# Kernel optimization log

Measured on AMD Instinct MI355X. Metric: run time of the kernel, lower is better.

## Reference

```python
import math
import jax, jax.numpy as jnp
from jax import lax
import numpy as np


D_MODEL = 1024
BATCH = 8
SEQ = 4096
DEPTH = 2

GRID_W = 64
CTX_LEN = 256
N_MIXERS = 4
GROUP_WIDTH = D_MODEL // N_MIXERS
MIX_WIDTH = N_MIXERS * GROUP_WIDTH
Q_BLOCK = 128
CHUNK = 128
ROPE_THETA = 10000.0
NORM_EPS = 1e-6
FFN_RES = 0.5
D_FF = ((8 * D_MODEL // 3 + 127) // 128) * 128
N_MOD = 9

A_HEADS = 4
A_V_DIM = GROUP_WIDTH // A_HEADS
A_QK_DIM = A_V_DIM // 2
B_HEADS = 4
B_KV_HEADS = 2
B_HEAD_DIM = GROUP_WIDTH // B_HEADS
C_GROUPS = 4
C_GROUP_DIM = GROUP_WIDTH // C_GROUPS
D_HEADS = 4
D_V_DIM = GROUP_WIDTH // D_HEADS
D_NOPE_DIM = D_V_DIM
D_ROPE_DIM = D_V_DIM // 2
D_Q_RANK = D_MODEL // 4
D_KV_RANK = D_MODEL // 8

IN_SIZES = (A_HEADS * 2 * A_QK_DIM, A_HEADS * 2 * A_QK_DIM, A_HEADS * A_V_DIM,
            B_HEADS * B_HEAD_DIM, B_KV_HEADS * B_HEAD_DIM, B_KV_HEADS * B_HEAD_DIM,
            GROUP_WIDTH, GROUP_WIDTH,
            D_Q_RANK, D_KV_RANK, D_ROPE_DIM)
IN_WIDTH = (2 * A_HEADS * 2 * A_QK_DIM + A_HEADS * A_V_DIM + B_HEADS * B_HEAD_DIM
            + 2 * B_KV_HEADS * B_HEAD_DIM + 2 * GROUP_WIDTH + D_Q_RANK + D_KV_RANK + D_ROPE_DIM)


def rms_norm(x, g):
    xf = x.astype(jnp.float32)
    y = xf * lax.rsqrt(jnp.mean(xf * xf, axis=-1, keepdims=True) + NORM_EPS)
    return (y * g.astype(jnp.float32)).astype(x.dtype)


def layer_norm(x, g, b):
    xf = x.astype(jnp.float32)
    mu = jnp.mean(xf, axis=-1, keepdims=True)
    xc = xf - mu
    y = xc * lax.rsqrt(jnp.mean(xc * xc, axis=-1, keepdims=True) + NORM_EPS)
    return (y * g.astype(jnp.float32) + b.astype(jnp.float32)).astype(x.dtype)


def split_cols(p, sizes):
    idx = [int(i) for i in np.cumsum(sizes)[:-1]]
    return jnp.split(p, idx, axis=-1)


def swiglu(h, w1, w2):
    g, u = jnp.split(h @ w1, 2, axis=-1)
    return (jax.nn.silu(g) * u) @ w2


def lambda_init(layer_idx):
    return 0.8 - 0.6 * math.exp(-0.3 * layer_idx)


def axial_rope_tables(n_rows, rot_dim):
    rows = jnp.repeat(jnp.arange(n_rows, dtype=jnp.float32), GRID_W)
    cols = jnp.tile(jnp.arange(GRID_W, dtype=jnp.float32), n_rows)
    axis_dim = rot_dim // 2
    inv_freq = ROPE_THETA ** (-jnp.arange(0, axis_dim, 2, dtype=jnp.float32) / axis_dim)
    ang_r = rows[:, None] * inv_freq[None, :]
    ang_c = cols[:, None] * inv_freq[None, :]
    return (jnp.cos(ang_r), jnp.sin(ang_r), jnp.cos(ang_c), jnp.sin(ang_c))


def apply_rope_axis(x, cos, sin):
    half = x.shape[-1] // 2
    shp = (1, x.shape[1]) + (1,) * (x.ndim - 3) + (half,)
    cos = cos.reshape(shp)
    sin = sin.reshape(shp)
    xf = x.astype(jnp.float32)
    x1, x2 = xf[..., :half], xf[..., half:]
    return jnp.concatenate([x1 * cos - x2 * sin, x2 * cos + x1 * sin], axis=-1).astype(x.dtype)


def apply_rope_2d(x, tabs):
    cr, sr, cc, sc = tabs
    a = x.shape[-1] // 2
    return jnp.concatenate([apply_rope_axis(x[..., :a], cr, sr),
                            apply_rope_axis(x[..., a:], cc, sc)], axis=-1)


def sweep_query_blocks(fn, q):
    b, s = q.shape[:2]
    nb = s // Q_BLOCK
    qb = jnp.moveaxis(q.reshape((b, nb, Q_BLOCK) + q.shape[2:]), 1, 0)
    out = jnp.moveaxis(lax.map(fn, qb), 0, 1)
    return out.reshape((b, s) + out.shape[3:])


def diff_core(q, k, v, lam, scale):
    s = jnp.einsum('bqhmd,bkhmd->bhmqk', q, k).astype(jnp.float32) * scale
    p = jax.nn.softmax(s, axis=-1)
    w = p[:, :, 0] - lam * p[:, :, 1]
    return jnp.einsum('bhqk,bkhd->bqhd', w.astype(v.dtype), v)


def gqa_core(q, k, v, scale):
    s = jnp.einsum('bqhgd,bkhd->bhgqk', q, k).astype(jnp.float32) * scale
    p = jax.nn.softmax(s, axis=-1).astype(v.dtype)
    return jnp.einsum('bhgqk,bkhd->bqhgd', p, v)


def diff_attention_group(pc, pl, lam_vecs, g_subln, lam_init, rope, need_ctx):
    def heads(q, k, v):
        b, s = q.shape[:2]
        return (q.reshape(b, s, A_HEADS, 2, A_QK_DIM), k.reshape(b, s, A_HEADS, 2, A_QK_DIM),
                v.reshape(b, s, A_HEADS, A_V_DIM))
    qc, kc, vc = heads(*pc)
    ql, kl, vl = heads(*pl)
    ql = apply_rope_2d(ql, rope)
    kl = apply_rope_2d(kl, rope)
    lv = lam_vecs.astype(jnp.float32)
    lam = jnp.exp(jnp.sum(lv[0] * lv[1])) - jnp.exp(jnp.sum(lv[2] * lv[3])) + lam_init
    scale = A_QK_DIM ** -0.5
    k_all = jnp.concatenate([kc, kl], axis=1)
    v_all = jnp.concatenate([vc, vl], axis=1)
    o_lat = sweep_query_blocks(lambda qb: diff_core(qb, k_all, v_all, lam, scale), ql)

    def finish(o):
        b, s = o.shape[:2]
        return (rms_norm(o, g_subln) * (1.0 - lam_init)).reshape(b, s, A_HEADS * A_V_DIM)
    o_ctx = finish(diff_core(qc, kc, vc, lam, scale)) if need_ctx else None
    return o_ctx, finish(o_lat)


def gqa_group(pc, pl, g_qn, g_kn, rope, need_ctx):
    def heads(q, k, v):
        b, s = q.shape[:2]
        q = rms_norm(q.reshape(b, s, B_HEADS, B_HEAD_DIM), g_qn)
        k = rms_norm(k.reshape(b, s, B_KV_HEADS, B_HEAD_DIM), g_kn)
        return q, k, v.reshape(b, s, B_KV_HEADS, B_HEAD_DIM)
    qc, kc, vc = heads(*pc)
    ql, kl, vl = heads(*pl)
    ql = apply_rope_2d(ql, rope)
    kl = apply_rope_2d(kl, rope)
    n_rep = B_HEADS // B_KV_HEADS

    def group(q):
        return q.reshape(q.shape[:2] + (B_KV_HEADS, n_rep, B_HEAD_DIM))

    def flat(o):
        return o.reshape(o.shape[:2] + (B_HEADS * B_HEAD_DIM,))
    scale = B_HEAD_DIM ** -0.5
    k_all = jnp.concatenate([kc, kl], axis=1)
    v_all = jnp.concatenate([vc, vl], axis=1)
    o_lat = sweep_query_blocks(lambda qb: gqa_core(qb, k_all, v_all, scale), group(ql))
    o_ctx = flat(gqa_core(group(qc), kc, vc, scale)) if need_ctx else None
    return o_ctx, flat(o_lat)


def chunk_gmlp(u, v, w_sp, b_sp, ln_g, ln_b):
    u = jax.nn.gelu(u)
    v = layer_norm(jax.nn.gelu(v), ln_g, ln_b)
    b, s, _ = v.shape
    vr = v.reshape(b, s // CHUNK, CHUNK, C_GROUPS, C_GROUP_DIM)
    mixed = jnp.einsum('gpq,bnqgc->bnpgc', w_sp, vr) + b_sp.T[None, None, :, :, None]
    return u * mixed.reshape(b, s, C_GROUPS * C_GROUP_DIM)


def mla_group(pc, pl, g_qa, w_uq, g_kva, w_ukv, rope, need_ctx):
    def expand(cq, ckv, kr):
        b, s = cq.shape[:2]
        q = (rms_norm(cq, g_qa) @ w_uq).reshape(b, s, D_HEADS, D_NOPE_DIM + D_ROPE_DIM)
        kv = (rms_norm(ckv, g_kva) @ w_ukv).reshape(b, s, D_HEADS, D_NOPE_DIM + D_V_DIM)
        return (q[..., :D_NOPE_DIM], q[..., D_NOPE_DIM:], kv[..., :D_NOPE_DIM],
                kv[..., D_NOPE_DIM:], kr[:, :, None, :])

    def assemble(qn, qr, kn, kr):
        q = jnp.concatenate([qn, qr], axis=-1)[:, :, :, None, :]
        k = jnp.concatenate([kn, jnp.broadcast_to(kr, kn.shape[:3] + (D_ROPE_DIM,))], axis=-1)
        return q, k
    qn_c, qr_c, kn_c, v_c, kr_c = expand(*pc)
    qn_l, qr_l, kn_l, v_l, kr_l = expand(*pl)
    qr_l = apply_rope_2d(qr_l, rope)
    kr_l = apply_rope_2d(kr_l, rope)
    q_c, k_c = assemble(qn_c, qr_c, kn_c, kr_c)
    q_l, k_l = assemble(qn_l, qr_l, kn_l, kr_l)
    scale = (D_NOPE_DIM + D_ROPE_DIM) ** -0.5

    def flat(o):
        return o.reshape(o.shape[:2] + (D_HEADS * D_V_DIM,))
    k_all = jnp.concatenate([k_c, k_l], axis=1)
    v_all = jnp.concatenate([v_c, v_l], axis=1)
    o_lat = sweep_query_blocks(lambda qb: gqa_core(qb, k_all, v_all, scale), q_l)
    o_ctx = flat(gqa_core(q_c, k_c, v_c, scale)) if need_ctx else None
    return o_ctx, flat(o_lat)


def trunk_layer(x_ctx, x_lat, mod_ctx, mod_lat, params, ropes, lam_init, need_ctx):
    (g_pre, g_post, w_ffn1_in, w_ffn1_out, w_ffn2_in, w_ffn2_out, w_in, w_out,
     lam_vecs, g_subln, g_qnorm, g_knorm, w_spatial, b_spatial, ln_g, ln_b,
     g_q_a, w_uq, g_kv_a, w_ukv) = params
    rope_a, rope_b, rope_d = ropes

    def mod(m, i):
        return m[:, i, None, :]

    def pre(xs, m, j):
        return rms_norm(xs, g_pre[j]) * (1.0 + mod(m, 3 * j + 1)) + mod(m, 3 * j)

    def post(xs, y, m, j, w):
        return xs + w * mod(m, 3 * j + 2) * rms_norm(y, g_post[j])

    x_ctx = post(x_ctx, swiglu(pre(x_ctx, mod_ctx, 0), w_ffn1_in, w_ffn1_out), mod_ctx, 0, FFN_RES)
    x_lat = post(x_lat, swiglu(pre(x_lat, mod_lat, 0), w_ffn1_in, w_ffn1_out), mod_lat, 0, FFN_RES)

    pc = split_cols(pre(x_ctx, mod_ctx, 1) @ w_in, IN_SIZES)
    pl = split_cols(pre(x_lat, mod_lat, 1) @ w_in, IN_SIZES)
    a_c, a_l = diff_attention_group(pc[0:3], pl[0:3], lam_vecs, g_subln, lam_init, rope_a, need_ctx)
    b_c, b_l = gqa_group(pc[3:6], pl[3:6], g_qnorm, g_knorm, rope_b, need_ctx)
    c_l = chunk_gmlp(pl[6], pl[7], w_spatial, b_spatial, ln_g, ln_b)
    d_c, d_l = mla_group(pc[8:11], pl[8:11], g_q_a, w_uq, g_kv_a, w_ukv, rope_d, need_ctx)
    y_lat = jnp.concatenate([a_l, b_l, c_l, d_l], axis=-1) @ w_out
    x_lat = post(x_lat, y_lat, mod_lat, 1, 1.0)

    x_lat = post(x_lat, swiglu(pre(x_lat, mod_lat, 2), w_ffn2_in, w_ffn2_out), mod_lat, 2, FFN_RES)

    if need_ctx:
        c_c = chunk_gmlp(pc[6], pc[7], w_spatial, b_spatial, ln_g, ln_b)
        y_ctx = jnp.concatenate([a_c, b_c, c_c, d_c], axis=-1) @ w_out
        x_ctx = post(x_ctx, y_ctx, mod_ctx, 1, 1.0)
        x_ctx = post(x_ctx, swiglu(pre(x_ctx, mod_ctx, 2), w_ffn2_in, w_ffn2_out), mod_ctx, 2, FFN_RES)
    return x_ctx, x_lat


def setup_inputs(seed: int = 0) -> dict:
    key = jax.random.key(seed)
    ks = jax.random.split(key, 26)
    f32 = jnp.float32
    L = DEPTH

    def nrm(k, shape, s):
        return jax.random.normal(k, shape, f32) * s

    def gain(k, shape):
        return 1.0 + 0.05 * jax.random.normal(k, shape, f32)
    return {
# ... rest of the reference not shown
```

## Files before the change

### kernel.hip

```cpp
#include <hip/hip_runtime.h>
#include <hip/hip_cooperative_groups.h>
#include <stdint.h>
#include <cstdio>
namespace cg = cooperative_groups;

#ifndef MULTI_LAUNCH
#define MULTI_LAUNCH 0
#endif

typedef unsigned short bf16_t;
using bf16x8 = __attribute__((ext_vector_type(8))) short;
using f32x16 = __attribute__((ext_vector_type(16))) float;
using u32x4 = __attribute__((ext_vector_type(4))) unsigned;
using u32x2 = __attribute__((ext_vector_type(2))) unsigned;

#define DI __device__ __forceinline__
#define MFMA32(a, b, c) __builtin_amdgcn_mfma_f32_32x32x16_bf16((a), (b), (c), 0, 0, 0)

constexpr int NT = 4352;
constexpr int NB = 8;
constexpr int MROWS = NB * NT;
constexpr int DM = 1024;
constexpr int DFF = 2816;
constexpr int NIN = 2304;
// ... 544 lines not shown
  G8_STAGE(G8_SA(0, 0), A, ga0, ga1, lda, 0, 0);
  G8_STAGE(G8_SB(0, 1), Bt, gb0, gb1, ldb, 128, 0);
  G8_STAGE(G8_SA(0, 1), A, ga0, ga1, lda, 128, 0);
  if (wr == 1) G8_BAR;
  G8_WAIT_V(4); G8_BAR;
  G8_STAGE(G8_SB(1, 0), Bt, gb0, gb1, ldb, 0, 1);
  G8_STAGE(G8_SA(1, 0), A, ga0, ga1, lda, 0, 1);
  G8_STAGE(G8_SB(1, 1), Bt, gb0, gb1, ldb, 128, 1);
  G8_WAIT_V(6); G8_BAR;
#pragma unroll 1
  for (int t = 0; t < nt - 2; t += 2) {
    G8_LDB(B0, 0, 0); G8_SCHED; G8_LDA(At, 0, 0); G8_STAGE(G8_SA(1, 1), A, ga0, ga1, lda, 128, t + 1);
    G8_WAIT_L(8); G8_BAR; G8_WAIT_L(0); G8_MMA(0, 0, At, B0); G8_BAR; G8_SCHED;
    G8_LDB(B1, 0, 1); G8_STAGE(G8_SB(0, 0), Bt, gb0, gb1, ldb, 0, t + 2);
    G8_BAR; G8_WAIT_L(0); G8_MMA(0, 1, At, B1); G8_BAR;
    G8_LDA(At, 0, 1); G8_STAGE(G8_SA(0, 0), A, ga0, ga1, lda, 0, t + 2);
    G8_BAR; G8_WAIT_L(0); G8_MMA(1, 0, At, B0); G8_BAR; G8_SCHED;
    G8_STAGE(G8_SB(0, 1), Bt, gb0, gb1, ldb, 128, t + 2);
    G8_WAIT_V(6); G8_BAR; G8_MMA(1, 1, At, B1); G8_BAR;
    G8_LDB(B0, 1, 0); G8_SCHED; G8_LDA(At, 1, 0); G8_STAGE(G8_SA(0, 1), A, ga0, ga1, lda, 128, t + 2);
    G8_WAIT_L(8); G8_BAR; G8_WAIT_L(0); G8_MMA(0, 0, At, B0); G8_BAR; G8_SCHED;
    G8_LDB(B1, 1, 1); G8_STAGE(G8_SB(1, 0), Bt, gb0, gb1, ldb, 0, t + 3);
    G8_BAR; G8_WAIT_L(0); G8_MMA(0, 1, At, B1); G8_BAR;
    G8_LDA(At, 1, 1); G8_STAGE(G8_SA(1, 0), A, ga0, ga1, lda, 0, t + 3);
    G8_BAR; G8_WAIT_L(0); G8_MMA(1, 0, At, B0); G8_BAR; G8_SCHED;
    G8_STAGE(G8_SB(1, 1), Bt, gb0, gb1, ldb, 128, t + 3);
    G8_WAIT_V(6); G8_BAR; G8_MMA(1, 1, At, B1); G8_BAR;
  }
  {
    G8_LDB(B0, 0, 0); G8_LDA(At, 0, 0); G8_STAGE(G8_SA(1, 1), A, ga0, ga1, lda, 128, nt - 1);
    G8_BAR; G8_WAIT_L(0); G8_MMA(0, 0, At, B0); G8_BAR;
    G8_LDB(B1, 0, 1); G8_BAR; G8_WAIT_L(0); G8_MMA(0, 1, At, B1); G8_BAR;
    G8_LDA(At, 0, 1); G8_WAIT_V(4); G8_BAR; G8_WAIT_L(0); G8_MMA(1, 0, At, B0); G8_MMA(1, 1, At, B1); G8_BAR;
  }
  {
    G8_LDB(B0, 1, 0); G8_LDA(At, 1, 0); G8_WAIT_V(2); G8_BAR; G8_WAIT_L(0); G8_MMA(0, 0, At, B0); G8_BAR;
    G8_LDB(B1, 1, 1); G8_WAIT_V(0); G8_BAR; G8_WAIT_L(0); G8_MMA(0, 1, At, B1); G8_BAR;
    G8_LDA(At, 1, 1); G8_BAR; G8_WAIT_L(0); G8_MMA(1, 0, At, B0); G8_MMA(1, 1, At, B1); G8_BAR;
  }
  if (wr == 0) G8_BAR;
}

DI void gemm8_tile(const Params& p, char* smem_g, int mode, const bf16_t* A, int lda, const bf16_t* Bt, int K, int rt,
                   int ct) {
  f32x4 acc[2][2][4][2];
  const int row0 = rt * 256, col0 = ct * 256;
  gemm8_mainloop(A + (size_t)row0 * lda, lda, Bt + (size_t)col0 * K, K, K,
                 (__attribute__((address_space(3))) char*)smem_g, acc);
  const int tid = otid();
  const int wid = tid >> 6, lane = tid & 63, wr = wid >> 2, wc = wid & 3, fr = lane & 15, fq = lane >> 4;
  const int b = row0 / NT;
  const int rw = row0 + wr * 64 + fq * 4;
  if (mode == EPI_SWIGLU) {
    bf16_t* act = p.r1;
#pragma unroll
    for (int ai = 0; ai < 2; ++ai)
#pragma unroll
      for (int m = 0; m < 4; ++m)
#pragma unroll
        for (int n = 0; n < 2; ++n)
#pragma unroll
          for (int j = 0; j < 4; ++j) {
            float g = acc[ai][0][m][n][j], u = acc[ai][1][m][n][j];
            act[(size_t)(rw + ai * 128 + m * 16 + j) * DFF + ct * 128 + wc * 32 + n * 16 + fr] = f2bf(silu(g) * u);
          }
  } else if (mode == EPI_Y) {
    bf16_t* y = p.r2;
#pragma unroll
    for (int ai = 0; ai < 2; ++ai)
#pragma unroll
      for (int bj = 0; bj < 2; ++bj)
#pragma unroll
        for (int m = 0; m < 4; ++m)
#pragma unroll
          for (int n = 0; n < 2; ++n)
#pragma unroll
            for (int j = 0; j < 4; ++j)
              y[(size_t)(rw + ai * 128 + m * 16 + j) * DM + col0 + bj * 128 + wc * 32 + n * 16 + fr] =
                  f2bf(acc[ai][bj][m][n][j]);
  } else {
    const int tw16 = row0 - b * NT + wr * 64 + (((fq & 1) << 1) | (fq >> 1)) * 4;
#pragma unroll
    for (int bj = 0; bj < 2; ++bj) {
      const int cb = col0 + bj * 128 + wc * 32;
      const bool isAv = (cb >= 512 && cb < 768);
      const bool isBv = (cb >= 1152 && cb < 1280);
      if (isAv || isBv) {
        bf16_t* vt;
        if (isAv) vt = p.r2 + VAT_OFF + (size_t)((b * 4 + (cb - 512) / 64) * 64 + (cb & 32)) * NT;
        else vt = p.r2 + VBT_OFF + (size_t)((b * 2 + (cb - 1152) / 64) * 64 + (cb & 32)) * NT;
#pragma unroll
        for (int ai = 0; ai < 2; ++ai)
#pragma unroll
          for (int m = 0; m < 4; ++m)
#pragma unroll
            for (int n = 0; n < 2; ++n) {
              u32x2 o;
              o[0] = pack2(acc[ai][bj][m][n][0], acc[ai][bj][m][n][1]);
              o[1] = pack2(acc[ai][bj][m][n][2], acc[ai][bj][m][n][3]);
              *(u32x2*)(vt + (size_t)(n * 16 + fr) * NT + tw16 + ai * 128 + m * 16) = o;
            }
      } else {
        bf16_t* pp = p.r1;
#pragma unroll
        for (int ai = 0; ai < 2; ++ai)
#pragma unroll
          for (int m = 0; m < 4; ++m)
#pragma unroll
            for (int n = 0; n < 2; ++n)
#pragma unroll
              for (int j = 0; j < 4; ++j)
                pp[(size_t)(rw + ai * 128 + m * 16 + j) * NIN + cb + n * 16 + fr] = f2bf(acc[ai][bj][m][n][j]);
      }
    }
  }
}

DI int xcd_vb(int bid, int nblk) {
  if (nblk & 7) return bid;
  return (bid & 7) * (nblk >> 3) + (bid >> 3);
}

DI void phase_gemm(const Params& p, char* smem, int bid, int nblk, int mode, int layer, const bf16_t* A, int lda,
                           const bf16_t* Bt, int K, int nct, bool lat_only) {
  const int nrt = lat_only ? 128 : 136;
  const int total = nrt * nct;
  for (int t = xcd_vb(bid, nblk); t < total; t += nblk) {
    int rti = t / nct, ct = t - rti * nct;
    int rt = lat_only ? lat_tile(rti) : rti;
    gemm8_tile(p, smem, mode, A, lda, Bt, K, rt, ct);
  }
}

DI void phase_rowprep(const Params& p, int bid, int nblk, int l) {
  const int tid = otid(); const int lane = tid & 63, w = tid >> 6;
  const int gw = bid * 8 + w, nw = nblk * 8;
  const float* __restrict__ ropeAc = p.rope;
  const float* __restrict__ ropeAs = p.rope + 512;
  const float* __restrict__ ropeBc = p.rope + 1024;
  const float* __restrict__ ropeBs = p.rope + 2048;
  const float gqn = p.g_qnorm[l * 64 + lane], gkn = p.g_knorm[l * 64 + lane];
  float lng[4], lnb[4], gqa[4], gkva[2];
#pragma unroll
  for (int i = 0; i < 4; ++i) {
    lng[i] = p.ln_g[l * 256 + i * 64 + lane];
    lnb[i] = p.ln_b[l * 256 + i * 64 + lane];
    gqa[i] = p.g_q_a[l * 256 + i * 64 + lane];
  }
  gkva[0] = p.g_kv_a[l * 128 + lane];
  gkva[1] = p.g_kv_a[l * 128 + 64 + lane];
  const float scaleA = 0.17677669529663687f * LOG2E;
  const float scaleB = 0.125f * LOG2E;
  bf16_t* __restrict__ qkv = p.r2;
  for (int R = gw; R < MROWS; R += nw) {
    const int b = R / NT, t = R - b * NT;
    const bool isctx = t < 256;
    const int pos = t - 256;
    const int prow = pos >> 6, pcol = pos & 63;
    bf16_t* P = p.r1 + (size_t)R * NIN;
    float va[8], vb[6], vc[8], vd[6], vkr;
#pragma unroll
    for (int i = 0; i < 8; ++i) va[i] = bf2f(P[i * 64 + lane]);
#pragma unroll
    for (int i = 0; i < 6; ++i) vb[i] = bf2f(P[768 + i * 64 + lane]);
#pragma unroll
    for (int i = 0; i < 8; ++i) vc[i] = bf2f(P[1280 + i * 64 + lane]);
#pragma unroll
    for (int i = 0; i < 6; ++i) vd[i] = bf2f(P[1792 + i * 64 + lane]);
    vkr = bf2f(P[2176 + (lane & 31)]);
    {
      const int d = lane & 31;
      const int pa = (d & 16) ? pcol : prow;
      float cs = 1.f, sn = 0.f;
      if (!isctx) { cs = ropeAc[pa * 8 + (d & 7)]; sn = ropeAs[pa * 8 + (d & 7)]; }
      const float sg = (d & 8) ? sn : -sn;
#pragma unroll
      for (int i = 0; i < 4; ++i) {
        const int hm = (i * 64 + lane) >> 5;
        float vq = va[i], vk = va[4 + i];
        float pq = __shfl_xor(vq, 8), pk = __shfl_xor(vk, 8);
        vq = vq * cs + sg * pq;
        vk = vk * cs + sg * pk;
        size_t o = ((size_t)(b * 8 + hm) * NT + t) * 32 + d;
        qkv[QA_OFF + o] = f2bf(vq * scaleA);
        qkv[KA_OFF + o] = f2bf(vk);
      }
    }
    {
      const int d = lane;
      const int pa = (d & 32) ? pcol : prow;
      float cs = 1.f, sn = 0.f;
      if (!isctx) { cs = ropeBc[pa * 16 + (d & 15)]; sn = ropeBs[pa * 16 + (d & 15)]; }
      const float sg = (d & 16) ? sn : -sn;
      float ss[6];
#pragma unroll
      for (int i = 0; i < 6; ++i) ss[i] = vb[i] * vb[i];
#pragma unroll
      for (int o = 32; o >= 1; o >>= 1)
#pragma unroll
        for (int i = 0; i < 6; ++i) ss[i] += __shfl_xor(ss[i], o);
#pragma unroll
      for (int i = 0; i < 6; ++i) {
        float v = vb[i] * rsqrtf(ss[i] * (1.f / 64.f) + EPS) * (i < 4 ? gqn : gkn);
        float pr = __shfl_xor(v, 16);
        v = v * cs + sg * pr;
        if (i < 4) qkv[QB_OFF + ((size_t)(b * 4 + i) * NT + t) * 64 + d] = f2bf(v * scaleB);
        else qkv[KB_OFF + ((size_t)(b * 2 + (i - 4)) * NT + t) * 64 + d] = f2bf(v);
      }
    }
    {
      float s1 = 0.f, sq = 0.f, skv = 0.f;
#pragma unroll
      for (int i = 0; i < 4; ++i) {
        vc[i] = gelu_tanh(vc[i]);
        vc[4 + i] = gelu_tanh(vc[4 + i]);
        s1 += vc[4 + i];
        sq += vd[i] * vd[i];
      }
      skv = vd[4] * vd[4] + vd[5] * vd[5];
#pragma unroll
      for (int o = 32; o >= 1; o >>= 1) {
        s1 += __shfl_xor(s1, o);
        sq += __shfl_xor(sq, o);
        skv += __shfl_xor(skv, o);
      }
      const float mu = s1 * (1.f / 256.f);
      float s2 = 0.f;
#pragma unroll
      for (int i = 0; i < 4; ++i) { vc[4 + i] -= mu; s2 += vc[4 + i] * vc[4 + i]; }
      s2 = wave_sum(s2);
      const float rln = rsqrtf(s2 * (1.f / 256.f) + EPS);
      const float rq = rsqrtf(sq * (1.f / 256.f) + EPS);
      const float rkv = rsqrtf(skv * (1.f / 128.f) + EPS);
#pragma unroll
      for (int i = 0; i < 4; ++i) {
        P[1280 + i * 64 + lane] = f2bf(vc[i]);
        P[1536 + i * 64 + lane] = f2bf(vc[4 + i] * rln * lng[i] + lnb[i]);
        P[1792 + i * 64 + lane] = f2bf(vd[i] * rq * gqa[i]);
      }
      P[2048 + lane] = f2bf(vd[4] * rkv * gkva[0]);
      P[2048 + 64 + lane] = f2bf(vd[5] * rkv * gkva[1]);
    }
    {
      const int d = lane & 31;
      float kr = vkr;
      float pr = __shfl_xor(kr, 8);
      if (!isctx) {
        const int pa = (d & 16) ? pcol : prow;
        kr = kr * ropeAc[pa * 8 + (d & 7)] + ((d & 8) ? pr : -pr) * ropeAs[pa * 8 + (d & 7)];
      }
      if (lane < 32) {
        const bf16_t kb = f2bf(kr);
#pragma unroll
        for (int hd = 0; hd < 4; ++hd) qkv[KD_OFF + ((size_t)(b * 4 + hd) * NT + t) * 96 + 64 + d] = kb;
      }
    }
  }
}

DI void gmlp_item(const Params& p, char* smem, int l, int ch, int g) {
  const int tid = otid(), lane = tid & 63, w = tid >> 6, r = lane & 31, hh = lane >> 5;
  const int R0 = ch * 128;
  bf16_t* vT = (bf16_t*)smem;
#pragma unroll
  for (int u = 0; u < 2; ++u) {
    const int cid = tid + u * NTHREADS;
    const int q = cid >> 3, cc = cid & 7;
    u32x4 v = *(const u32x4*)(p.r1 + (size_t)(R0 + q) * NIN + 1536 + g * 64 + cc * 8);
#pragma unroll
    for (int j = 0; j < 4; ++j) {
      vT[(cc * 8 + 2 * j) * 136 + q] = (bf16_t)(v[j] & 0xffffu);
      vT[(cc * 8 + 2 * j + 1) * 136 + q] = (bf16_t)(v[j] >> 16);
    }
  }
  __syncthreads();
  const int wp = w >> 1, wc = w & 1;
  const bf16_t* wsp = p.wts + (size_t)l * LAYER_W + OFF_WSP + (size_t)g * 16384;
  f32x16 acc;
#pragma unroll
  for (int e = 0; e < 16; ++e) acc[e] = 0.f;
#pragma unroll
  for (int ks = 0; ks < 8; ++ks) {
    bf16x8 a = *(const bf16x8*)(wsp + (wp * 32 + r) * 128 + ks * 16 + hh * 8);
    bf16x8 bb = *(const bf16x8*)(vT + (wc * 32 + r) * 136 + ks * 16 + hh * 8);
    acc = MFMA32(a, bb, acc);
  }
  const int c = g * 64 + wc * 32 + r;
#pragma unroll
  for (int e = 0; e < 16; ++e) {
    const int pp = wp * 32 + crow(e, hh);
    const float u = bf2f(p.r1[(size_t)(R0 + pp) * NIN + 1280 + c]);
    const float mixed = acc[e] + p.b_spatial[(size_t)l * 512 + g * 128 + pp];
    p.h[(size_t)(R0 + pp) * DM + 512 + c] = f2bf(u * mixed);
  }
  __syncthreads();
}

DI void phase_dexp_gmlp(const Params& p, char* smem, int bid, int nblk, int l) {
  const bool lat_only = (l == 1);
  const bf16_t* wl = p.wts + (size_t)l * LAYER_W;
  const int nch = lat_only ? 256 : 272;
  const int total = 272 + 272 + nch * 4;
  for (int t = xcd_vb(bid, nblk); t < total; t += nblk) {
    if (t < 272) {
      gemm_tile(p, smem, EPI_UQ, l, p.r1 + 1792, NIN, wl + OFF_WUQ, 256, t >> 1, t & 1);
    } else if (t < 544) {
      int u = t - 272;
      gemm_tile(p, smem, EPI_UKV, l, p.r1 + 2048, NIN, wl + OFF_WUKV, 128, u >> 1, u & 1);
    } else {
      int u = t - 544;
      int ci = u >> 2, g = u & 3;
      int ch = lat_only ? ((ci >> 5) * 34 + 2 + (ci & 31)) : ci;
      gmlp_item(p, smem, l, ch, g);
    }
  }
}

template <int CPR>
DI int kswz(int c, int row) {
  if (CPR == 4) return c ^ ((row >> 2) & 3);
  if (CPR == 8) return c ^ ((row >> 1) & 7);
  return (c & 12) | ((c & 3) ^ ((row >> 2) & 3));
}

template <int DQK, int NMAP>
DI void attn_item(const bf16_t* __restrict__ Qb, const bf16_t* __restrict__ Kb, const bf16_t* __restrict__ Vt,
                  int q0, int nkeys, bf16_t* __restrict__ outp, char* smem_g, float lam, float post_scale,
                  const float* __restrict__ g_subln) {
  typedef __attribute__((address_space(3))) char lchar;
  lchar* smem = (lchar*)smem_g;
  constexpr int CPR = DQK / 8;
  constexpr int KMAPB = 64 * CPR * 16;
  constexpr int KBYTES = NMAP * KMAPB;
  constexpr int STAGE = KBYTES + 8192;
  constexpr int NS = 5;
  constexpr int NKS = KBYTES / 16;
  constexpr int GK = (NKS + NTHREADS - 1) / NTHREADS;
  constexpr int KK = DQK / 16;
  constexpr float THR = 6.0f;
  const int tid = otid();
  const int lane = tid & 63, w = tid >> 6, r = lane & 31, hh = lane >> 5;

  asm volatile("s_waitcnt vmcnt(0)" ::: "memory");
  __builtin_amdgcn_s_barrier();
  asm volatile("" ::: "memory");

  bf16x8 qf[NMAP][KK];
  {
    const int qrow = q0 + w * 32 + r;
#pragma unroll
    for (int m = 0; m < NMAP; ++m)
#pragma unroll
      for (int kk = 0; kk < KK; ++kk)
        qf[m][kk] = *(const bf16x8*)(Qb + (size_t)m * NT * DQK + (size_t)qrow * DQK + kk * 16 + hh * 8);
  }
  const bf16_t* ksrc[GK];
  int kslot[GK];
#pragma unroll
  for (int u = 0; u < GK; ++u) {
    int sl = tid + u * NTHREADS;
    if (sl >= NKS) sl = tid;
    const int m = sl / (64 * CPR), rem = sl % (64 * CPR), row = rem / CPR, cp = rem % CPR;
    const int c = kswz<CPR>(cp, row);
    ksrc[u] = Kb + (size_t)m * NT * DQK + (size_t)row * DQK + c * 8;
    kslot[u] = sl * 16;
  }
  const int vrow = tid >> 3, vcp = tid & 7;
  const bf16_t* vsrc = Vt + (size_t)vrow * NT + ((vcp ^ ((vrow >> 1) & 7)) * 8);
  const int vslot = KBYTES + tid * 16;
  const int nt = nkeys >> 6;

#define ATT_ISSUE(tile, stoff)                                                                                    \
  do {                                                                                                            \
    const int _tl = (tile) < nt ? (tile) : nt - 1;                                                                \
    lchar* _st = smem + (stoff);                                                                                  \
    _Pragma("unroll") for (int u = 0; u < GK; ++u) __builtin_amdgcn_global_load_lds(                              \
        (const unsigned*)(ksrc[u] + (size_t)_tl * 64 * DQK), (lds_u32*)(_st + kslot[u]), 16, 0, 0);                \
    __builtin_amdgcn_global_load_lds((const unsigned*)(vsrc + _tl * 64), (lds_u32*)(_st + vslot), 16, 0, 0);      \
  } while (0)
#define ATT_WAITG()                                                    \
  do {                                                                 \
    if (GK == 1) asm volatile("s_waitcnt vmcnt(2)" ::: "memory");      \
    else asm volatile("s_waitcnt vmcnt(3)" ::: "memory");              \
  } while (0)

  f32x16 O[NMAP][2];
  float mrun[NMAP], lrun[NMAP];
#pragma unroll
  for (int m = 0; m < NMAP; ++m) {
    mrun[m] = 0.f;
    lrun[m] = 0.f;
#pragma unroll
    for (int d = 0; d < 2; ++d)
#pragma unroll
      for (int e = 0; e < 16; ++e) O[m][d][e] = 0.f;
  }
  const int kq = (r >> 2) & 3, k8 = (r >> 1) & 7;
  const int koff = r * (CPR * 16), voff = r * 128;

#define ATT_QK(Sx, so, m, base)                                                                          \
  do {                                                                                                   \
    _Pragma("unroll") for (int t2 = 0; t2 < 2; ++t2) {                                                   \
      _Pragma("unroll") for (int e = 0; e < 16; ++e) Sx[t2][e] = -(base);                                \
      _Pragma("unroll") for (int kk = 0; kk < KK; ++kk) {                                                \
        const int c = kk * 2 + hh;                                                                       \
        const int cp = (CPR == 8) ? (c ^ k8) : ((c & 12) | ((c & 3) ^ kq));                              \
        bf16x8 a = *(const bf16x8*)(smem + (so) + (m) * KMAPB + t2 * 32 * (CPR * 16) + koff + cp * 16);  \
        Sx[t2] = MFMA32(a, qf[m][kk], Sx[t2]);                                                           \
      }                                                                                                  \
    }                                                                                                    \
  } while (0)
#define ATT_PV(Px, so, m)                                                                                \
// ... 4 lines not shown
      bf16x8 vf = *(const bf16x8*)(smem + (so) + KBYTES + d * 32 * 128 + voff + ((c ^ k8) * 16));        \
      O[m][d] = MFMA32(vf, Px[t2][s2], O[m][d]);                                                         \
    }                                                                                                    \
  } while (0)
#define ATT_SOFTMAX(Sx, sbase, Px, m, first)                                                             \
  do {                                                                                                   \
    float mx = fmaxf(Sx[0][0], Sx[1][0]);                                                                \
    _Pragma("unroll") for (int e = 1; e < 16; ++e) mx = max3f(mx, Sx[0][e], Sx[1][e]);                   \
    mx = fmaxf(mx, __shfl_xor(mx, 32));                                                                  \
    const float drift = mrun[m] - (sbase);                                                               \
    const float mxr = mx - drift;                                                                        \
    const bool up = (first) || (mxr > THR);                                                              \
    if (__builtin_amdgcn_ballot_w64(up || (drift != 0.f)) != 0ull) {                                     \
      const float sh = up ? mxr : 0.f;                                                                   \
      const float alpha = (first) ? 1.f : __builtin_amdgcn_exp2f(-sh);                                   \
      mrun[m] += sh;                                                                                     \
      lrun[m] *= alpha;                                                                                  \
      _Pragma("unroll") for (int d = 0; d < 2; ++d) _Pragma("unroll") for (int e = 0; e < 16; ++e)       \
          O[m][d][e] *= alpha;                                                                           \
      const float tot = drift + sh;                                                                      \
      _Pragma("unroll") for (int t2 = 0; t2 < 2; ++t2) _Pragma("unroll") for (int e = 0; e < 16; ++e)    \
          Sx[t2][e] -= tot;                                                                              \
    }                                                                                                    \
    float sum = 0.f;                                                                                     \
    _Pragma("unroll") for (int t2 = 0; t2 < 2; ++t2) _Pragma("unroll") for (int e = 0; e < 16; ++e) {    \
      float pv = __builtin_amdgcn_exp2f(Sx[t2][e]);                                                      \
      Sx[t2][e] = pv;                                                                                    \
      sum += pv;                                                                                         \
    }                                                                                                    \
    lrun[m] += sum;                                                                                      \
    _Pragma("unroll") for (int t2 = 0; t2 < 2; ++t2) _Pragma("unroll") for (int s2 = 0; s2 < 2; ++s2) {  \
      u32x4 pk;                                                                                          \
      _Pragma("unroll") for (int j = 0; j < 4; ++j)                                                      \
          pk[j] = pack2(Sx[t2][8 * s2 + 2 * j], Sx[t2][8 * s2 + 2 * j + 1]);                             \
      Px[t2][s2] = __builtin_bit_cast(bf16x8, pk);                                                       \
    }                                                                                                    \
  } while (0)

  f32x16 Sa[2], Sb[2];
  bf16x8 Pa[2][2], Pb[2][2];
  float basea = 0.f, baseb = 0.f;
#pragma unroll
  for (int t2 = 0; t2 < 2; ++t2)
#pragma unroll
    for (int s2 = 0; s2 < 2; ++s2) {
      u32x4 z = {0u, 0u, 0u, 0u};
      Pa[t2][s2] = __builtin_bit_cast(bf16x8, z);
      Pb[t2][s2] = __builtin_bit_cast(bf16x8, z);
    }
  ATT_ISSUE(0, 0);
  ATT_ISSUE(1, STAGE);
  ATT_ISSUE(2, 2 * STAGE);
  if (GK == 1) asm volatile("s_waitcnt vmcnt(4)" ::: "memory");
  else asm volatile("s_waitcnt vmcnt(6)" ::: "memory");
  __builtin_amdgcn_s_barrier();
  asm volatile("" ::: "memory");
  ATT_QK(Sa, 0, 0, 0.f);
  int sp = 0, sc = 0, sn = STAGE, si = 3 * STAGE;
#define ATT_ADV()                                         \
  do {                                                    \
    sp = sc; sc = sn;                                     \
    sn = (sn + STAGE == NS * STAGE) ? 0 : sn + STAGE;     \
    si = (si + STAGE == NS * STAGE) ? 0 : si + STAGE;     \
  } while (0)
  if (NMAP == 2) {
#pragma unroll 1
    for (int j = 0; j < nt; ++j) {
      ATT_WAITG();
      __builtin_amdgcn_s_barrier();
      asm volatile("" ::: "memory");
      ATT_ISSUE(j + 3, si);
      baseb = mrun[NMAP - 1];
      ATT_QK(Sb, sc, NMAP - 1, baseb);
      ATT_PV(Pb, sp, NMAP - 1);
      ATT_SOFTMAX(Sa, basea, Pa, 0, (j == 0));
      basea = mrun[0];
      ATT_QK(Sa, sn, 0, basea);
      ATT_PV(Pa, sc, 0);
      ATT_SOFTMAX(Sb, baseb, Pb, NMAP - 1, (j == 0));
      ATT_ADV();
    }
    ATT_PV(Pb, sp, NMAP - 1);
  } else {
#pragma unroll 1
    for (int j = 0; j < nt; j += 2) {
      ATT_WAITG();
      __builtin_amdgcn_s_barrier();
      asm volatile("" ::: "memory");
      ATT_ISSUE(j + 3, si);
      baseb = mrun[0];
      ATT_QK(Sb, sn, 0, baseb);
      ATT_PV(Pb, sp, 0);
      ATT_SOFTMAX(Sa, basea, Pa, 0, (j == 0));
      ATT_ADV();
      ATT_WAITG();
      __builtin_amdgcn_s_barrier();
      asm volatile("" ::: "memory");
      ATT_ISSUE(j + 4, si);
      basea = mrun[0];
      ATT_QK(Sa, sn, 0, basea);
      ATT_PV(Pa, sp, 0);
      ATT_SOFTMAX(Sb, baseb, Pb, 0, false);
      ATT_ADV();
    }
    ATT_PV(Pb, sp, 0);
  }
#undef ATT_ISSUE
#undef ATT_WAITG
#undef ATT_QK
#undef ATT_PV
#undef ATT_SOFTMAX
#undef ATT_ADV
  asm volatile("s_waitcnt vmcnt(0)" ::: "memory");
#pragma unroll
  for (int m = 0; m < NMAP; ++m) lrun[m] += __shfl_xor(lrun[m], 32);
  bf16_t* orow = outp + (size_t)(w * 32 + r) * DM;
  if (NMAP == 1) {
    const float inv = 1.f / lrun[0];
#pragma unroll
    for (int d = 0; d < 2; ++d)
#pragma unroll
      for (int e4 = 0; e4 < 4; ++e4) {
        u32x2 o;
        o[0] = pack2(O[0][d][e4 * 4 + 0] * inv, O[0][d][e4 * 4 + 1] * inv);
        o[1] = pack2(O[0][d][e4 * 4 + 2] * inv, O[0][d][e4 * 4 + 3] * inv);
        *(u32x2*)(orow + d * 32 + 8 * e4 + 4 * hh) = o;
      }
  } else {
    const float i1 = 1.f / lrun[0], i2 = lam / lrun[NMAP - 1];
    float ss = 0.f;
#pragma unroll
    for (int d = 0; d < 2; ++d)
#pragma unroll
      for (int e = 0; e < 16; ++e) {
        float o = O[0][d][e] * i1 - O[NMAP - 1][d][e] * i2;
        O[0][d][e] = o;
        ss += o * o;
      }
    ss += __shfl_xor(ss, 32);
    const float rstd = rsqrtf(ss * (1.f / 64.f) + EPS) * post_scale;
#pragma unroll
    for (int d = 0; d < 2; ++d)
#pragma unroll
      for (int e4 = 0; e4 < 4; ++e4) {
        const int dv = d * 32 + 8 * e4 + 4 * hh;
        u32x2 o;
        o[0] = pack2(O[0][d][e4 * 4 + 0] * rstd * g_subln[dv + 0], O[0][d][e4 * 4 + 1] * rstd * g_subln[dv + 1]);
        o[1] = pack2(O[0][d][e4 * 4 + 2] * rstd * g_subln[dv + 2], O[0][d][e4 * 4 + 3] * rstd * g_subln[dv + 3]);
        *(u32x2*)(orow + dv) = o;
      }
  }
}

DI void phase_attn(const Params& p, char* smem, int bid, int nblk, int l) {
  const bool lat_only = (l == 1);
  const int nq = lat_only ? 16 : 17;
  const int per = NB * 4 * nq;
  const int total = 3 * per;
  const float lam_init = (l == 0) ? 0.2f : 0.35550906759096927f;
  float lam;
  {
    const float* lv = p.lam_vecs + l * 128;
    float s1 = 0.f, s2 = 0.f;
    for (int i = 0; i < 32; ++i) { s1 += lv[i] * lv[32 + i]; s2 += lv[64 + i] * lv[96 + i]; }
    lam = __builtin_amdgcn_exp2f(s1 * LOG2E) - __builtin_amdgcn_exp2f(s2 * LOG2E) + lam_init;
  }
  for (int t = xcd_vb(bid, nblk); t < total; t += nblk) {
    const int mixer = t / per;
    int u = t - mixer * per;
    const int bh = u / nq;
    int qb = u - bh * nq;
    if (lat_only) qb += 1;
    const int b = bh >> 2, hd = bh & 3;
    const int q0 = qb * 256;
    const int nkeys = (qb == 0) ? 256 : NT;
    bf16_t* mixrow = p.h + ((size_t)b * NT + q0) * DM;
    if (mixer == 0) {
      attn_item<32, 2>(p.r2 + QA_OFF + (size_t)(b * 4 + hd) * 2 * NT * 32, p.r2 + KA_OFF + (size_t)(b * 4 + hd) * 2 * NT * 32,
                       p.r2 + VAT_OFF + (size_t)(b * 4 + hd) * 64 * NT, q0, nkeys, mixrow + hd * 64, smem, lam,
                       1.f - lam_init, p.g_subln + l * 64);
    } else if (mixer == 1) {
      attn_item<96, 1>(p.r2 + QD_OFF + (size_t)(b * 4 + hd) * NT * 96, p.r2 + KD_OFF + (size_t)(b * 4 + hd) * NT * 96,
                       p.r2 + VDT_OFF + (size_t)(b * 4 + hd) * 64 * NT, q0, nkeys, mixrow + 768 + hd * 64, smem, 0.f, 0.f,
                       nullptr);
    } else {
      attn_item<64, 1>(p.r2 + QB_OFF + (size_t)(b * 4 + hd) * NT * 64, p.r2 + KB_OFF + (size_t)(b * 2 + (hd >> 1)) * NT * 64,
                       p.r2 + VBT_OFF + (size_t)(b * 2 + (hd >> 1)) * 64 * NT, q0, nkeys, mixrow + 256 + hd * 64, smem, 0.f,
                       0.f, nullptr);
    }
  }
}


#define XB_TMO      128
#define XB_XCNT(j)  (256  + 64 * (j))
#define XB_XSUB(j)  (1280 + 64 * (j))
#define XB_XGEN(j)  (2304 + 64 * (j))
#define XB_TOP      3328
#define XB_TOPGEN   3392
#define XCD_BAR_WORDS 3456
#define XB_SPIN_CAP (1u << 18)
#define LAS __attribute__((address_space(3)))
DI unsigned xb_ld(unsigned* p) { return __hip_atomic_load(p, __ATOMIC_RELAXED, __HIP_MEMORY_SCOPE_AGENT); }
DI unsigned xb_add(unsigned* p, unsigned v) { return __hip_atomic_fetch_add(p, v, __ATOMIC_RELAXED, __HIP_MEMORY_SCOPE_AGENT); }
DI unsigned xb_xcc_id() { return (unsigned)__builtin_amdgcn_s_getreg((3 << 11) | 20) & 0xFu; }
#define XB_SPIN(cond, bar) do { unsigned _sp = 0; while (cond) { __builtin_amdgcn_s_sleep(1); \
    if ((++_sp & 255u) == 0u) { if (xb_ld(&(bar)[XB_TMO])) break; if (_sp > XB_SPIN_CAP) { atomicAdd(&(bar)[XB_TMO], 1u); break; } } } } while (0)
struct XcdBarrier { unsigned* bar; unsigned x; volatile LAS unsigned* st; };
DI XcdBarrier xcd_barrier_post(unsigned* bar, volatile LAS unsigned* st) {
  XcdBarrier b; b.bar = bar; b.x = xb_xcc_id(); b.st = st;
  if (threadIdx.x == 0) (void)xb_add(&bar[XB_XCNT(b.x)], 1u);
  return b;
}
DI void xcd_barrier_complete(unsigned* bar, unsigned x, unsigned& nloc, unsigned& nx) {
  const unsigned G = gridDim.x * gridDim.y * gridDim.z;
  unsigned sum, cnt, mine, sp = 0u;
  for (;;) {
    sum = 0u; cnt = 0u; mine = 0u;
#pragma unroll
    for (unsigned j = 0; j < 16; ++j) { const unsigned c = xb_ld(&bar[XB_XCNT(j)]); sum += c; cnt += (c > 0u) ? 1u : 0u; mine = (j == x) ? c : mine; }
    if (sum == G) break;
    __builtin_amdgcn_s_sleep(1);
    if ((++sp & 255u) == 0u) { if (xb_ld(&bar[XB_TMO])) break; if (sp > XB_SPIN_CAP) { atomicAdd(&bar[XB_TMO], 1u); break; } }
  }
  nloc = mine > 0u ? mine : 1u; nx = cnt > 0u ? cnt : 1u;
}
DI void xcd_barrier(const XcdBarrier& b) {
  asm volatile("s_waitcnt vmcnt(0)" ::: "memory");
  __syncthreads();
  if (threadIdx.x == 0) {
    unsigned* bar = b.bar;
    __builtin_amdgcn_s_waitcnt(0);
    unsigned nloc = b.st[0], nx = b.st[1];
    if (nloc == 0u) { xcd_barrier_complete(bar, b.x, nloc, nx); b.st[0] = nloc; b.st[1] = nx; }
    const unsigned old = xb_add(&bar[XB_XSUB(b.x)], 1u);
    const unsigned gen = old / nloc;
    if (old + 1u == (gen + 1u) * nloc) {
      __builtin_amdgcn_fence(__ATOMIC_RELEASE, "agent");
      asm volatile("s_waitcnt vmcnt(0)" ::: "memory");
      const unsigned og = xb_add(&bar[XB_TOP], 1u);
      const unsigned tg = og / nx;
      if (og + 1u == (tg + 1u) * nx) xb_add(&bar[XB_TOPGEN], 1u);
      else XB_SPIN(xb_ld(&bar[XB_TOPGEN]) == tg, bar);
      __builtin_amdgcn_fence(__ATOMIC_ACQUIRE, "agent");
      xb_add(&bar[XB_XGEN(b.x)], 1u);
      asm volatile("s_waitcnt vmcnt(0)" ::: "memory");
    } else {
      XB_SPIN(xb_ld(&bar[XB_XGEN(b.x)]) == gen, bar);
      __builtin_amdgcn_fence(__ATOMIC_ACQUIRE, "agent");
      asm volatile("s_waitcnt vmcnt(0)" ::: "memory");
    }
  }
  __syncthreads();
}

DI const Params& kp() {
  auto k = __builtin_amdgcn_kernarg_segment_ptr();
  asm volatile("" : "+s"(k));
  return *(const Params*)k;
}

#ifndef PROG
#define PROG 0xBA9876543210ull
#define NSTEP 12
#endif
constexpr int N_PHASES = 2 + 2 * NSTEP;
#ifndef PMASK
#define PMASK 0xffff
#endif
#define PM(k) ((PMASK >> (k)) & 1)
#ifndef REPMASK
#define REPMASK 0
#endif

__global__ void __launch_bounds__(NTHREADS) trunk_megakernel(Params p) {
  __shared__ __attribute__((aligned(16))) char smem[131072 + 16];
  cg::grid_group grid = cg::this_grid();
  const int bid = blockIdx.x, nblk = gridDim.x;
  if (threadIdx.x == 0) *(uint4*)(smem + 131072) = make_uint4(0u, 0u, 0u, 0u);
  __syncthreads();
  XcdBarrier xb;
  xb.bar = p.bar; xb.x = 0; xb.st = (volatile LAS unsigned*)(smem + 131072);
  if (p.phase_hi - p.phase_lo > 1) xb = xcd_barrier_post(p.bar, (volatile LAS unsigned*)(smem + 131072));
#pragma unroll 1
  for (int ph = p.phase_lo; ph < p.phase_hi; ++ph) {
    if (ph == 0) {
      if (PM(12)) phase_setup(kp(), smem, bid, nblk);
    } else if (ph == 1) {
      if (PM(13)) phase_rowpass(kp(), bid, nblk, 0, -1, 0.f, 0, 0, true, false);
    } else {
      const int l = (ph - 2) / NSTEP, s = (int)((PROG >> (4 * ((ph - 2) % NSTEP))) & 15ull);


      const bool lo = (l == 1);
      switch (s) {
        case 0: if (PM(0)) phase_gemm(kp(), smem, bid, nblk, EPI_SWIGLU, l, kp().h, DM, kp().wts + (size_t)l * LAYER_W + OFF_W1, DM, 22, false); break;
        case 1: if (PM(1)) phase_gemm(kp(), smem, bid, nblk, EPI_Y, l, kp().r1, DFF, kp().wts + (size_t)l * LAYER_W + OFF_W2, DFF, 4, false); break;
        case 2: if (PM(2)) phase_rowpass(kp(), bid, nblk, l, 0, 0.5f, l, 1, l == 0, false); break;
        case 3: if (PM(3)) phase_gemm(kp(), smem, bid, nblk, EPI_WIN, l, kp().h, DM, kp().wts + (size_t)l * LAYER_W + OFF_WIN, DM, 9, false); break;
        case 4: if (PM(4)) phase_rowprep(kp(), bid, nblk, l); break;
        case 5: if (PM(5)) phase_dexp_gmlp(kp(), smem, bid, nblk, l); break;
        case 6: if (PM(6)) phase_attn(kp(), smem, bid, nblk, l); break;
        case 7: if (PM(7)) phase_gemm(kp(), smem, bid, nblk, EPI_Y, l, kp().h, DM, kp().wts + (size_t)l * LAYER_W + OFF_WOUT, DM, 4, lo); break;
        case 8: if (PM(8)) phase_rowpass(kp(), bid, nblk, l, 1, 1.0f, l, 2, false, lo); break;
        case 9: if (PM(9)) phase_gemm(kp(), smem, bid, nblk, EPI_SWIGLU, l, kp().h, DM, kp().wts + (size_t)l * LAYER_W + OFF_W3, DM, 22, lo); break;
        case 10: if (PM(10)) phase_gemm(kp(), smem, bid, nblk, EPI_Y, l, kp().r1, DFF, kp().wts + (size_t)l * LAYER_W + OFF_W4, DFF, 4, lo); break;
        default: if (PM(11)) phase_rowpass(kp(), bid, nblk, l, 2, 0.5f, l + 1, (l == 0) ? 0 : -1, false, lo); break;
      }
    }
    if (ph + 1 < p.phase_hi) { if (ph == 0) grid.sync(); else xcd_barrier(xb); }
  }
}

extern "C" void kernel_launch(void* const* d_in, const int* in_sizes, int n_in, void* d_out, int out_size, void* d_ws,
                              size_t ws_size, hipStream_t stream) {
  static int grid_blocks = 0;
  if (!grid_blocks) {
    int dev = 0, cus = 0, per_cu = 0;
    hipGetDevice(&dev);
    hipDeviceGetAttribute(&cus, hipDeviceAttributeMultiprocessorCount, dev);
    hipOccupancyMaxActiveBlocksPerMultiprocessor(&per_cu, trunk_megakernel, NTHREADS, 0);
    if (per_cu < 1) per_cu = 1;
    if (per_cu > 1) per_cu = 1;
    grid_blocks = cus * per_cu;
  }
  Params p{};
  const float** pf = (const float**)&p;
  for (int i = 0; i < 26; ++i) pf[i] = (const float*)d_in[i];
  p.out = (float*)d_out;
  char* ws = (char*)d_ws;
  size_t off = 0;
  auto take = [&](size_t bytes) { char* q = ws + off; off += (bytes + 255) & ~(size_t)255; return q; };
  p.wts = (bf16_t*)take(2 * LAYER_W * 2);
  p.mods = (float*)take((size_t)2 * 9 * 9216 * 4);
  p.rope = (float*)take(3072 * 4);
  p.xctx = (float*)take((size_t)2048 * 1024 * 4);
  p.h = (bf16_t*)take((size_t)MROWS * DM * 2);
  p.r1 = (bf16_t*)take((size_t)MROWS * DFF * 2);
  p.r2 = (bf16_t*)take((size_t)MROWS * NIN * 2);
  p.bar = (unsigned*)take(XCD_BAR_WORDS * 4);
  hipMemsetAsync(p.bar, 0, XCD_BAR_WORDS * 4, stream);
// ... 19 lines not shown
```

Baseline: 5.654 ms.

## Add 512-query attention items for mixers B/D and prefetch rows in rope prep

Adds an attention variant in which each wave handles two 32-row query groups (512 queries per block) for the MLA and GQA mixers. Each K/V tile staged in LDS through a 4-stage global_load_lds pipeline is then reused across twice as many queries, which roughly halves K/V traffic for those mixers. The scheduler is rebuilt so context query blocks run as separate short items. The rope/qkv prep loop now gives each wave a contiguous range of rows and software-prefetches the next row's inputs into registers. The costs are higher register pressure, since O and S double per wave, and fewer, larger work items, which may worsen load balance.

Result: faster. 5.429 ms (-4.0%).

```diff
diff --git a/kernel.hip b/kernel.hip
--- a/kernel.hip
+++ b/kernel.hip
@@ -720,7 +720,20 @@
   const float scaleA = 0.17677669529663687f * LOG2E;
   const float scaleB = 0.125f * LOG2E;
   bf16_t* __restrict__ qkv = p.r2;
-  for (int R = gw; R < MROWS; R += nw) {
+  const int rpw = (MROWS + nw - 1) / nw;
+  const int r_begin = gw * rpw, r_end = (r_begin + rpw < MROWS) ? r_begin + rpw : MROWS;
+  float na[8], nb_[6], nc[8], nd[6], nkr = 0.f;
+#define RPREP_LOAD(Rr)                                                                   \
+  do {                                                                                   \
+    const bf16_t* _P = p.r1 + (size_t)(Rr) * NIN;                                        \
+    _Pragma("unroll") for (int i = 0; i < 8; ++i) na[i] = bf2f(_P[i * 64 + lane]);       \
+    _Pragma("unroll") for (int i = 0; i < 6; ++i) nb_[i] = bf2f(_P[768 + i * 64 + lane]); \
+    _Pragma("unroll") for (int i = 0; i < 8; ++i) nc[i] = bf2f(_P[1280 + i * 64 + lane]); \
+    _Pragma("unroll") for (int i = 0; i < 6; ++i) nd[i] = bf2f(_P[1792 + i * 64 + lane]); \
+    nkr = bf2f(_P[2176 + (lane & 31)]);                                                  \
+  } while (0)
+  if (r_begin < r_end) RPREP_LOAD(r_begin);
+  for (int R = r_begin; R < r_end; ++R) {
     const int b = R / NT, t = R - b * NT;
     const bool isctx = t < 256;
     const int pos = t - 256;
@@ -728,14 +741,11 @@
     bf16_t* P = p.r1 + (size_t)R * NIN;
     float va[8], vb[6], vc[8], vd[6], vkr;
 #pragma unroll
-    for (int i = 0; i < 8; ++i) va[i] = bf2f(P[i * 64 + lane]);
-#pragma unroll
-    for (int i = 0; i < 6; ++i) vb[i] = bf2f(P[768 + i * 64 + lane]);
-#pragma unroll
-    for (int i = 0; i < 8; ++i) vc[i] = bf2f(P[1280 + i * 64 + lane]);
-#pragma unroll
-    for (int i = 0; i < 6; ++i) vd[i] = bf2f(P[1792 + i * 64 + lane]);
-    vkr = bf2f(P[2176 + (lane & 31)]);
+    for (int i = 0; i < 8; ++i) { va[i] = na[i]; vc[i] = nc[i]; }
+#pragma unroll
+    for (int i = 0; i < 6; ++i) { vb[i] = nb_[i]; vd[i] = nd[i]; }
+    vkr = nkr;
+    if (R + 1 < r_end) RPREP_LOAD(R + 1);
     {
       const int d = lane & 31;
       const int pa = (d & 16) ? pcol : prow;
@@ -826,6 +836,7 @@
   }
 }
 
+#undef RPREP_LOAD
 DI void gmlp_item(const Params& p, char* smem, int l, int ch, int g) {
   const int tid = otid(), lane = tid & 63, w = tid >> 6, r = lane & 31, hh = lane >> 5;
   const int R0 = ch * 128;
@@ -1136,6 +1147,171 @@
   }
 }
 
+
+template <int DQK>
+DI void attn_item_w64(const bf16_t* __restrict__ Qb, const bf16_t* __restrict__ Kb, const bf16_t* __restrict__ Vt,
+                      int q0, int nkeys, bf16_t* __restrict__ outp, char* smem_g) {
+  typedef __attribute__((address_space(3))) char lchar;
+  lchar* smem = (lchar*)smem_g;
+  constexpr int CPR = DQK / 8;
+  constexpr int KBYTES = 64 * CPR * 16;
+  constexpr int STAGE = KBYTES + 8192;
+  constexpr int NS = 4;
+  constexpr int NKS = KBYTES / 16;
+  constexpr int GK = (NKS + NTHREADS - 1) / NTHREADS;
+  constexpr int KK = DQK / 16;
+  constexpr float THR = 6.0f;
+  const int tid = otid();
+  const int lane = tid & 63, w = tid >> 6, r = lane & 31, hh = lane >> 5;
+
+  asm volatile("s_waitcnt vmcnt(0)" ::: "memory");
+  __builtin_amdgcn_s_barrier();
+  asm volatile("" ::: "memory");
+
+  bf16x8 qf[2][KK];
+#pragma unroll
+  for (int g = 0; g < 2; ++g) {
+    const int qrow = q0 + w * 64 + g * 32 + r;
+#pragma unroll
+    for (int kk = 0; kk < KK; ++kk) qf[g][kk] = *(const bf16x8*)(Qb + (size_t)qrow * DQK + kk * 16 + hh * 8);
+  }
+  const bf16_t* ksrc[GK];
+  int kslot[GK];
+#pragma unroll
+  for (int u = 0; u < GK; ++u) {
+    int sl = tid + u * NTHREADS;
+    if (sl >= NKS) sl = tid;
+    const int row = sl / CPR, cp = sl % CPR;
+    const int c = kswz<CPR>(cp, row);
+    ksrc[u] = Kb + (size_t)row * DQK + c * 8;
+    kslot[u] = sl * 16;
+  }
+  const int vrow = tid >> 3, vcp = tid & 7;
+  const bf16_t* vsrc = Vt + (size_t)vrow * NT + ((vcp ^ ((vrow >> 1) & 7)) * 8);
+  const int vslot = KBYTES + tid * 16;
+  const int nt = nkeys >> 6;
+#define ATT_ISSUE(tile)                                                                                           \
+  do {                                                                                                            \
+    const int _tl = (tile) < nt ? (tile) : nt - 1;                                                                \
+    lchar* _st = smem + ((tile) & (NS - 1)) * STAGE;                                                              \
+    _Pragma("unroll") for (int u = 0; u < GK; ++u) __builtin_amdgcn_global_load_lds(                              \
+        (const unsigned*)(ksrc[u] + (size_t)_tl * 64 * DQK), (lds_u32*)(_st + kslot[u]), 16, 0, 0);                \
+    __builtin_amdgcn_global_load_lds((const unsigned*)(vsrc + _tl * 64), (lds_u32*)(_st + vslot), 16, 0, 0);      \
+  } while (0)
+  f32x16 O[2][2];
+  float mrun[2], lrun[2];
+#pragma unroll
+  for (int g = 0; g < 2; ++g) {
+    mrun[g] = 0.f;
+    lrun[g] = 0.f;
+#pragma unroll
+    for (int d = 0; d < 2; ++d)
+#pragma unroll
+      for (int e = 0; e < 16; ++e) O[g][d][e] = 0.f;
+  }
+  ATT_ISSUE(0);
+  ATT_ISSUE(1);
+  ATT_ISSUE(2);
+  const int kq = (r >> 2) & 3, k8 = (r >> 1) & 7;
+#pragma unroll 1
+  for (int it = 0; it < nt; ++it) {
+    if (GK == 1) asm volatile("s_waitcnt vmcnt(4)" ::: "memory");
+    else asm volatile("s_waitcnt vmcnt(6)" ::: "memory");
+    __builtin_amdgcn_s_barrier();
+    asm volatile("" ::: "memory");
+    ATT_ISSUE(it + 3);
+    const lchar* cur = smem + (it & (NS - 1)) * STAGE;
+    f32x16 S[2][2];
+#pragma unroll
+    for (int g = 0; g < 2; ++g)
+#pragma unroll
+      for (int t2 = 0; t2 < 2; ++t2)
+#pragma unroll
+        for (int e = 0; e < 16; ++e) S[g][t2][e] = -mrun[g];
+#pragma unroll
+    for (int kk = 0; kk < KK; ++kk)
+#pragma unroll
+      for (int t2 = 0; t2 < 2; ++t2) {
+        const int c = kk * 2 + hh;
+        const int cp = (CPR == 8) ? (c ^ k8) : ((c & 12) | ((c & 3) ^ kq));
+        bf16x8 a = *(const bf16x8*)(cur + (t2 * 32 + r) * (CPR * 16) + cp * 16);
+#pragma unroll
+        for (int g = 0; g < 2; ++g) S[g][t2] = MFMA32(a, qf[g][kk], S[g][t2]);
+      }
+    bf16x8 pb[2][2][2];
+#pragma unroll
+    for (int g = 0; g < 2; ++g) {
+      float mx = fmaxf(S[g][0][0], S[g][1][0]);
+#pragma unroll
+      for (int e = 1; e < 16; ++e) mx = max3f(mx, S[g][0][e], S[g][1][e]);
+      mx = fmaxf(mx, __shfl_xor(mx, 32));
+      const bool need = (it == 0) || (mx > THR);
+      if (__builtin_amdgcn_ballot_w64(need) != 0ull) {
+        const float sh = need ? mx : 0.f;
+        const float alpha = (it == 0) ? 1.f : __builtin_amdgcn_exp2f(-sh);
+        mrun[g] += sh;
+        lrun[g] *= alpha;
+#pragma unroll
+        for (int d = 0; d < 2; ++d)
+#pragma unroll
+          for (int e = 0; e < 16; ++e) O[g][d][e] *= alpha;
+#pragma unroll
+        for (int t2 = 0; t2 < 2; ++t2)
+#pragma unroll
+          for (int e = 0; e < 16; ++e) S[g][t2][e] -= sh;
+      }
+      float sum = 0.f;
+#pragma unroll
+      for (int t2 = 0; t2 < 2; ++t2)
+#pragma unroll
+        for (int e = 0; e < 16; ++e) {
+          float pv = __builtin_amdgcn_exp2f(S[g][t2][e]);
+          S[g][t2][e] = pv;
+          sum += pv;
+        }
+      lrun[g] += sum;
+#pragma unroll
+      for (int t2 = 0; t2 < 2; ++t2)
+#pragma unroll
+        for (int s2 = 0; s2 < 2; ++s2) {
+          u32x4 pk;
+#pragma unroll
+          for (int j = 0; j < 4; ++j) pk[j] = pack2(S[g][t2][8 * s2 + 2 * j], S[g][t2][8 * s2 + 2 * j + 1]);
+          pb[g][t2][s2] = __builtin_bit_cast(bf16x8, pk);
+        }
+    }
+    const lchar* vs = cur + KBYTES;
+#pragma unroll
+    for (int d = 0; d < 2; ++d)
+#pragma unroll
+      for (int t2 = 0; t2 < 2; ++t2)
+#pragma unroll
+        for (int s2 = 0; s2 < 2; ++s2) {
+          const int c = t2 * 4 + s2 * 2 + hh;
+          bf16x8 vf = *(const bf16x8*)(vs + (d * 32 + r) * 128 + ((c ^ k8) * 16));
+#pragma unroll
+          for (int g = 0; g < 2; ++g) O[g][d] = MFMA32(vf, pb[g][t2][s2], O[g][d]);
+        }
+  }
+#undef ATT_ISSUE
+  asm volatile("s_waitcnt vmcnt(0)" ::: "memory");
+#pragma unroll
+  for (int g = 0; g < 2; ++g) {
+    const float l = lrun[g] + __shfl_xor(lrun[g], 32);
+    const float inv = 1.f / l;
+    bf16_t* orow = outp + (size_t)(w * 64 + g * 32 + r) * DM;
+#pragma unroll
+    for (int d = 0; d < 2; ++d)
+#pragma unroll
+      for (int e4 = 0; e4 < 4; ++e4) {
+        u32x2 o;
+        o[0] = pack2(O[g][d][e4 * 4 + 0] * inv, O[g][d][e4 * 4 + 1] * inv);
+        o[1] = pack2(O[g][d][e4 * 4 + 2] * inv, O[g][d][e4 * 4 + 3] * inv);
+        *(u32x2*)(orow + d * 32 + 8 * e4 + 4 * hh) = o;
+      }
+  }
+}
+
 DI void phase_attn(const Params& p, char* smem, int bid, int nblk, int l) {
   const bool lat_only = (l == 1);
   const int nq = lat_only ? 16 : 17;
@@ -1149,28 +1325,33 @@
     for (int i = 0; i < 32; ++i) { s1 += lv[i] * lv[32 + i]; s2 += lv[64 + i] * lv[96 + i]; }
     lam = __builtin_amdgcn_exp2f(s1 * LOG2E) - __builtin_amdgcn_exp2f(s2 * LOG2E) + lam_init;
   }
-  for (int t = xcd_vb(bid, nblk); t < total; t += nblk) {
-    const int mixer = t / per;
-    int u = t - mixer * per;
-    const int bh = u / nq;
-    int qb = u - bh * nq;
-    if (lat_only) qb += 1;
+  const int nA = NB * 4 * 16, nW = NB * 4 * 8;
+  const int nlat = nA + 2 * nW;
+  const int total_items = nlat + (lat_only ? 0 : 3 * NB * 4);
+  for (int t = xcd_vb(bid, nblk); t < total_items; t += nblk) {
+    int mixer, bh, q0, nkeys = NT;
+    bool wide = false;
+    if (t < nA) { mixer = 0; bh = t >> 4; q0 = ((t & 15) + 1) * 256; }
+    else if (t < nlat) { const int u = t - nA; mixer = 1 + u / nW; const int v = u % nW; bh = v >> 3; q0 = 256 + (v & 7) * 512; wide = true; }
+    else { const int u = t - nlat; mixer = u / (NB * 4); bh = u % (NB * 4); q0 = 0; nkeys = 256; }
     const int b = bh >> 2, hd = bh & 3;
-    const int q0 = qb * 256;
-    const int nkeys = (qb == 0) ? 256 : NT;
     bf16_t* mixrow = p.h + ((size_t)b * NT + q0) * DM;
     if (mixer == 0) {
       attn_item<32, 2>(p.r2 + QA_OFF + (size_t)(b * 4 + hd) * 2 * NT * 32, p.r2 + KA_OFF + (size_t)(b * 4 + hd) * 2 * NT * 32,
                        p.r2 + VAT_OFF + (size_t)(b * 4 + hd) * 64 * NT, q0, nkeys, mixrow + hd * 64, smem, lam,
                        1.f - lam_init, p.g_subln + l * 64);
     } else if (mixer == 1) {
-      attn_item<96, 1>(p.r2 + QD_OFF + (size_t)(b * 4 + hd) * NT * 96, p.r2 + KD_OFF + (size_t)(b * 4 + hd) * NT * 96,
-                       p.r2 + VDT_OFF + (size_t)(b * 4 + hd) * 64 * NT, q0, nkeys, mixrow + 768 + hd * 64, smem, 0.f, 0.f,
-                       nullptr);
+      const bf16_t* Q = p.r2 + QD_OFF + (size_t)(b * 4 + hd) * NT * 96;
+      const bf16_t* K = p.r2 + KD_OFF + (size_t)(b * 4 + hd) * NT * 96;
+      const bf16_t* V = p.r2 + VDT_OFF + (size_t)(b * 4 + hd) * 64 * NT;
+      if (wide) attn_item_w64<96>(Q, K, V, q0, nkeys, mixrow + 768 + hd * 64, smem);
+      else attn_item<96, 1>(Q, K, V, q0, nkeys, mixrow + 768 + hd * 64, smem, 0.f, 0.f, nullptr);
     } else {
-      attn_item<64, 1>(p.r2 + QB_OFF + (size_t)(b * 4 + hd) * NT * 64, p.r2 + KB_OFF + (size_t)(b * 2 + (hd >> 1)) * NT * 64,
-                       p.r2 + VBT_OFF + (size_t)(b * 2 + (hd >> 1)) * 64 * NT, q0, nkeys, mixrow + 256 + hd * 64, smem, 0.f,
-                       0.f, nullptr);
+      const bf16_t* Q = p.r2 + QB_OFF + (size_t)(b * 4 + hd) * NT * 64;
+      const bf16_t* K = p.r2 + KB_OFF + (size_t)(b * 2 + (hd >> 1)) * NT * 64;
+      const bf16_t* V = p.r2 + VBT_OFF + (size_t)(b * 2 + (hd >> 1)) * 64 * NT;
+      if (wide) attn_item_w64<64>(Q, K, V, q0, nkeys, mixrow + 256 + hd * 64, smem);
+      else attn_item<64, 1>(Q, K, V, q0, nkeys, mixrow + 256 + hd * 64, smem, 0.f, 0.f, nullptr);
     }
   }
 }
```
